# Optimization experiments

Hardware: AMD Instinct MI355X
Metric: run time of the kernel (lower is better)

Reference implementation:

```python
"""Hybrid streaming-encoder trunk: 4 post-norm (DeepNorm) layers with Hymba-style parallel head groups.

Each layer applies one combined input projection of the normalised stream. Its columns are partitioned among
  * stick-breaking attention (8 heads x 64; strictly causal; no softmax, no positional encoding),
  * a Conformer convolution module (GLU -> causal depthwise conv width 31 -> LayerNorm -> swish), 256 channels,
  * a short gated convolution (B * conv3(C * h)), 256 channels.
Each group output is RMS-normalised with a learned gain. The groups are concatenated and passed through one output
projection, then x <- LN(alpha*x + mix). A squared-ReLU MLP follows with x <- LN(alpha*x + mlp).
16 learned meta tokens are prepended before layer 0 and dropped at the end.

Inputs:  x (BATCH, SEQ, D_MODEL) float32 plus per-layer parameters stacked along a leading DEPTH axis.
Output:  (BATCH, SEQ, D_MODEL).
All mixers are frame-causal (conv: left padded; attention: key s < query t), which implies chunk-causality for
chunks of CHUNK frames.
"""
import jax, jax.numpy as jnp
from jax import lax

D_MODEL = 1024
BATCH = 16
SEQ = 2048
DEPTH = 4

N_META = 16
D_MIX = D_MODEL
SB_HEAD_DIM = 64
SB_WIDTH = D_MIX // 2
SB_HEADS = SB_WIDTH // SB_HEAD_DIM
CONF_WIDTH = D_MIX // 4
CONF_KERNEL = 31
SC_WIDTH = D_MIX - SB_WIDTH - CONF_WIDTH
SC_KERNEL = 3
D_IN = 3 * SB_WIDTH + 2 * CONF_WIDTH + 3 * SC_WIDTH
D_FF = 4 * D_MODEL
QBLOCK = 128
DEEPNORM_ALPHA = (2.0 * DEPTH) ** 0.25
DEEPNORM_BETA = (8.0 * DEPTH) ** -0.25
LN_EPS = 1e-5
RMS_EPS = 1e-6


def layer_norm(x, g, b):
    xf = x.astype(jnp.float32)
    mu = jnp.mean(xf, axis=-1, keepdims=True)
    var = jnp.mean(jnp.square(xf - mu), axis=-1, keepdims=True)
    out = (xf - mu) * lax.rsqrt(var + LN_EPS) * g.astype(jnp.float32) + b.astype(jnp.float32)
    return out.astype(x.dtype)


def rms_norm(x, g):
    xf = x.astype(jnp.float32)
    out = xf * lax.rsqrt(jnp.mean(jnp.square(xf), axis=-1, keepdims=True) + RMS_EPS) * g.astype(jnp.float32)
    return out.astype(x.dtype)


def causal_depthwise_conv(x, w):
    """x: (B, L, C), w: (K, C); y[t] = sum_k w[k] * x[t - (K-1) + k] (left zero padding)."""
    k_width, ch = w.shape
    return lax.conv_general_dilated(
        x, w[:, None, :].astype(x.dtype), window_strides=(1,), padding=[(k_width - 1, 0)],
        dimension_numbers=("NWC", "WIO", "NWC"), feature_group_count=ch)


def stick_breaking_attention(q, k, v):
    """q, k, v: (B, H, L, Dh). A[t,s] = beta[t,s] * prod_{s<j<t} (1 - beta[t,j]), beta = sigmoid(q.k/sqrt(d)), s < t.
    Swept in QBLOCK-query blocks; each block reads only the key prefix up to its last query."""
    bsz, n_heads, length, dh = q.shape
    n_blk = -(-length // QBLOCK)
    pad = ((0, 0), (0, 0), (0, n_blk * QBLOCK - length), (0, 0))
    q, k, v = jnp.pad(q, pad), jnp.pad(k, pad), jnp.pad(v, pad)
    scale = dh ** -0.5
    outs = []
    for i in range(n_blk):
        q0, kend = i * QBLOCK, (i + 1) * QBLOCK
        qb = q[:, :, q0:kend].astype(jnp.float32)
        kb = k[:, :, :kend].astype(jnp.float32)
        vb = v[:, :, :kend].astype(jnp.float32)
        z = jnp.einsum("bhtd,bhsd->bhts", qb, kb) * scale
        t_idx = q0 + jnp.arange(QBLOCK)[:, None]
        s_idx = jnp.arange(kend)[None, :]
        past = s_idx < t_idx
        log_keep = jnp.where(past, -jax.nn.softplus(z), 0.0)
        between = lax.cumsum(log_keep, axis=3, reverse=True) - log_keep
        log_a = jax.nn.log_sigmoid(z) + between
        a = jnp.where(past, jnp.exp(log_a), 0.0)
        outs.append(jnp.einsum("bhts,bhsd->bhtd", a, vb))
    o = jnp.concatenate(outs, axis=2)[:, :, :length]
    return o.astype(v.dtype)


def conformer_conv(u, w_dw, b_dw, ln_g, ln_b):
    """u: (B, L, 2*CONF_WIDTH) pointwise-projected input -> GLU -> causal depthwise conv -> LayerNorm -> swish."""
    a, gate = jnp.split(u, 2, axis=-1)
    h = a * jax.nn.sigmoid(gate)
    h = causal_depthwise_conv(h, w_dw) + b_dw.astype(h.dtype)
    h = layer_norm(h, ln_g, ln_b)
    return jax.nn.swish(h)


def short_gated_conv(u, w_dw):
    """u: (B, L, 3*SC_WIDTH) = [B, C, h]; returns B * conv3(C * h)."""
    b_gate, c_gate, h = jnp.split(u, 3, axis=-1)
    return b_gate * causal_depthwise_conv(c_gate * h, w_dw)


def hybrid_mixer(h, w_in, w_conf_dw, b_conf_dw, ln_conf_g, ln_conf_b, w_short_dw, g_mix, w_out):
    bsz, length, _ = h.shape
    u = h @ w_in
    q, k, v, conf_in, sc_in = jnp.split(
        u, [SB_WIDTH, 2 * SB_WIDTH, 3 * SB_WIDTH, 3 * SB_WIDTH + 2 * CONF_WIDTH], axis=-1)

    def to_heads(t):
        return t.reshape(bsz, length, SB_HEADS, SB_HEAD_DIM).transpose(0, 2, 1, 3)

    o_sb = stick_breaking_attention(to_heads(q), to_heads(k), to_heads(v))
    o_sb = o_sb.transpose(0, 2, 1, 3).reshape(bsz, length, SB_WIDTH)
    o_conf = conformer_conv(conf_in, w_conf_dw, b_conf_dw, ln_conf_g, ln_conf_b)
    o_sc = short_gated_conv(sc_in, w_short_dw)
    g_sb, g_conf, g_sc = jnp.split(g_mix, [SB_WIDTH, SB_WIDTH + CONF_WIDTH])
    y = jnp.concatenate([rms_norm(o_sb, g_sb), rms_norm(o_conf, g_conf), rms_norm(o_sc, g_sc)], axis=-1)
    return y @ w_out


def squared_relu_mlp(h, w1, w2):
    return jnp.square(jax.nn.relu(h @ w1)) @ w2


def setup_inputs(seed: int = 0) -> dict:
    key = jax.random.key(seed)
    ks = jax.random.split(key, 20)
    f32 = jnp.float32

    def nrm(k, shape, scale):
        return jax.random.normal(k, shape, f32) * scale

    return {
        "x": nrm(ks[0], (BATCH, SEQ, D_MODEL), 1.0),
        "meta_tokens": nrm(ks[1], (N_META, D_MODEL), 1.0),
        "ln_in_g": 1.0 + nrm(ks[2], (D_MODEL,), 0.01),
        "ln_in_b": nrm(ks[3], (D_MODEL,), 0.01),
        "w_in": nrm(ks[4], (DEPTH, D_MODEL, D_IN), D_MODEL ** -0.5),
        "w_conf_dw": nrm(ks[5], (DEPTH, CONF_KERNEL, CONF_WIDTH), CONF_KERNEL ** -0.5),
        "b_conf_dw": nrm(ks[6], (DEPTH, CONF_WIDTH), 0.01),
        "ln_conf_g": 1.0 + nrm(ks[7], (DEPTH, CONF_WIDTH), 0.01),
        "ln_conf_b": nrm(ks[8], (DEPTH, CONF_WIDTH), 0.01),
        "w_short_dw": nrm(ks[9], (DEPTH, SC_KERNEL, SC_WIDTH), SC_KERNEL ** -0.5),
        "g_mix": 1.0 + nrm(ks[10], (DEPTH, D_MIX), 0.01),
        "w_out": nrm(ks[11], (DEPTH, D_MIX, D_MODEL), D_MIX ** -0.5 * DEEPNORM_BETA),
        "ln_mix_g": 1.0 + nrm(ks[12], (DEPTH, D_MODEL), 0.01),
        "ln_mix_b": nrm(ks[13], (DEPTH, D_MODEL), 0.01),
        "w_ff1": nrm(ks[14], (DEPTH, D_MODEL, D_FF), D_MODEL ** -0.5),
        "w_ff2": nrm(ks[15], (DEPTH, D_FF, D_MODEL), D_FF ** -0.5 * DEEPNORM_BETA),
        "ln_ff_g": 1.0 + nrm(ks[16], (DEPTH, D_MODEL), 0.01),
        "ln_ff_b": nrm(ks[17], (DEPTH, D_MODEL), 0.01),
    }


def reference(x, meta_tokens, ln_in_g, ln_in_b, w_in, w_conf_dw, b_conf_dw, ln_conf_g, ln_conf_b,
              w_short_dw, g_mix, w_out, ln_mix_g, ln_mix_b, w_ff1, w_ff2, ln_ff_g, ln_ff_b):
    bsz = x.shape[0]
    meta = jnp.broadcast_to(meta_tokens[None].astype(x.dtype), (bsz, N_META, D_MODEL))
    h = layer_norm(jnp.concatenate([meta, x], axis=1), ln_in_g, ln_in_b)
    for l in range(DEPTH):
        mix = hybrid_mixer(h, w_in[l], w_conf_dw[l], b_conf_dw[l], ln_conf_g[l], ln_conf_b[l],
                           w_short_dw[l], g_mix[l], w_out[l])
        h = layer_norm(DEEPNORM_ALPHA * h + mix, ln_mix_g[l], ln_mix_b[l])
        ff = squared_relu_mlp(h, w_ff1[l], w_ff2[l])
        h = layer_norm(DEEPNORM_ALPHA * h + ff, ln_ff_g[l], ln_ff_b[l])
    return h[:, N_META:]
```

## Files before the change

kernel.hip:

```cpp
#include <hip/hip_runtime.h>
#include <hip/hip_cooperative_groups.h>
#include <cstdint>
#include <cstdio>
namespace cg = cooperative_groups;

#ifndef ONE_LAUNCH
#define ONE_LAUNCH 1
#endif

#define DEV __device__ __forceinline__
__device__ __forceinline__ int tid_() { int t = threadIdx.x; asm volatile("" : "+v"(t)); return t; }
typedef unsigned short bf16_t;
typedef short bf16x8 __attribute__((ext_vector_type(8)));
typedef float f32x4 __attribute__((ext_vector_type(4)));
typedef float f32x16 __attribute__((ext_vector_type(16)));

constexpr int D = 1024, NB = 16, SEQ = 2048, NMETA = 16;
constexpr int MX = NB * SEQ;
constexpr int MTOT = MX + NB * NMETA;
constexpr int DIN = 2816, DFF = 4096, DEPTH = 4;
constexpr float ALPHA = 1.681792830507429f;
constexpr float QSCALE = 0.125f * 1.4426950408889634f;
constexpr int NTHREADS = 512;
constexpr int LDS_BYTES = 131072;

struct Params {
    const float *x, *meta, *ln_in_g, *ln_in_b, *w_in, *w_conf_dw, *b_conf_dw, *ln_conf_g, *ln_conf_b, *w_short_dw, *g_mix,
        *w_out, *ln_mix_g, *ln_mix_b, *w_ff1, *w_ff2, *ln_ff_g, *ln_ff_b;
    float* out;
    bf16_t *wt_in, *wt_out, *wt_ff1, *wt_ff2, *hb, *u, *y, *hid;
    float* zmeta;
};

DEV unsigned pk_bf16(float lo, float hi) { unsigned r; asm("v_cvt_pk_bf16_f32 %0, %1, %2" : "=v"(r) : "v"(lo), "v"(hi)); return r; }
DEV float bflo(unsigned w) { return __uint_as_float(w << 16); }
DEV float bfhi(unsigned w) { return __uint_as_float(w & 0xffff0000u); }
DEV float wave_sum(float v) {
#pragma unroll
    for (int o = 32; o >= 1; o >>= 1) v += __shfl_xor(v, o);
    return v;
}
DEV float* zrow(const Params& p, int row) { return row < MX ? p.out + (size_t)row * D : p.zmeta + (size_t)(row - MX) * D; }
DEV int row_of(int b, int q) { return q < NMETA ? MX + b * NMETA + q : b * SEQ + (q - NMETA); }

DEV void transpose_unit(const float* __restrict__ W, bf16_t* __restrict__ Wt, int K, int N, int kt, int nt, float* tile) {
    const int tid = tid_();
    {
        const int kr = tid >> 3, nc = (tid & 7) * 8;
        const float* src = W + (size_t)(kt * 64 + kr) * N + nt * 64 + nc;
        const float4 a = *(const float4*)src, b = *(const float4*)(src + 4);
        float* t = tile + kr * 65 + nc;
        t[0] = a.x; t[1] = a.y; t[2] = a.z; t[3] = a.w; t[4] = b.x; t[5] = b.y; t[6] = b.z; t[7] = b.w;
    }
    __syncthreads();
    {
        const int n = tid >> 3, kc = (tid & 7) * 8;
        const float* t = tile + kc * 65 + n;
        uint4 w;
        w.x = pk_bf16(t[0], t[65]); w.y = pk_bf16(t[130], t[195]); w.z = pk_bf16(t[260], t[325]); w.w = pk_bf16(t[390], t[455]);
        *(uint4*)(Wt + (size_t)(nt * 64 + n) * K + kt * 64 + kc) = w;
    }
    __syncthreads();
}

DEV void ln_row_store(const float4 (&v)[4], const float* __restrict__ g, const float* __restrict__ b, bf16_t* dst, float* dstf, int lane) {
    float s = 0.f;
#pragma unroll
    for (int i = 0; i < 4; ++i) s += (v[i].x + v[i].y) + (v[i].z + v[i].w);
    const float mu = wave_sum(s) * (1.0f / D);
    float q = 0.f;
#pragma unroll
    for (int i = 0; i < 4; ++i) { const float a = v[i].x - mu, bb = v[i].y - mu, c = v[i].z - mu, d = v[i].w - mu; q += (a * a + bb * bb) + (c * c + d * d); }
    const float rstd = rsqrtf(wave_sum(q) * (1.0f / D) + 1e-5f);
#pragma unroll
    for (int i = 0; i < 4; ++i) {
        const int col = lane * 4 + 256 * i;
        const float4 gg = *(const float4*)(g + col), bb = *(const float4*)(b + col);
        float4 o;
        o.x = (v[i].x - mu) * rstd * gg.x + bb.x; o.y = (v[i].y - mu) * rstd * gg.y + bb.y;
        o.z = (v[i].z - mu) * rstd * gg.z + bb.z; o.w = (v[i].w - mu) * rstd * gg.w + bb.w;
        if (dst) { uint2 w; w.x = pk_bf16(o.x, o.y); w.y = pk_bf16(o.z, o.w); *(uint2*)(dst + col) = w; }
        if (dstf) *(float4*)(dstf + col) = o;
    }
}

DEV void prologue_phase(const Params& p, char* smem) {
    float* tile = (float*)smem;
    const int n_in = 16 * 44, n_out = 16 * 16, n_f1 = 16 * 64, n_f2 = 64 * 16;
    const int per_layer = n_in + n_out + n_f1 + n_f2;
    for (int u = blockIdx.x; u < per_layer * DEPTH; u += gridDim.x) {
        const int l = u / per_layer; int r = u % per_layer;
        if (r < n_in) { transpose_unit(p.w_in + (size_t)l * D * DIN, p.wt_in + (size_t)l * D * DIN, D, DIN, r / 44, r % 44, tile); continue; }
        r -= n_in;
        if (r < n_out) { transpose_unit(p.w_out + (size_t)l * D * D, p.wt_out + (size_t)l * D * D, D, D, r / 16, r % 16, tile); continue; }
        r -= n_out;
        if (r < n_f1) { transpose_unit(p.w_ff1 + (size_t)l * D * DFF, p.wt_ff1 + (size_t)l * D * DFF, D, DFF, r / 64, r % 64, tile); continue; }
        r -= n_f1;
        transpose_unit(p.w_ff2 + (size_t)l * D * DFF, p.wt_ff2 + (size_t)l * D * DFF, DFF, D, r / 16, r % 16, tile);
    }
    const int tid = tid_(), wid = tid >> 6, lane = tid & 63;
    for (int row = blockIdx.x * 8 + wid; row < MTOT; row += gridDim.x * 8) {
        const float* src = row < MX ? p.x + (size_t)row * D : p.meta + (size_t)((row - MX) & 15) * D;
        float4 v[4];
#pragma unroll
        for (int i = 0; i < 4; ++i) v[i] = *(const float4*)(src + lane * 4 + 256 * i);
        ln_row_store(v, p.ln_in_g, p.ln_in_b, p.hb + (size_t)row * D, nullptr, lane);
    }
}

DEV void ln_phase(const Params& p, const float* g, const float* b, bool final) {
    const int tid = tid_(), wid = tid >> 6, lane = tid & 63;
    for (int row = blockIdx.x * 8 + wid; row < MTOT; row += gridDim.x * 8) {
        float* src = zrow(p, row);
        float4 v[4];
#pragma unroll
        for (int i = 0; i < 4; ++i) v[i] = *(const float4*)(src + lane * 4 + 256 * i);
        if (final) { if (row < MX) ln_row_store(v, g, b, nullptr, src, lane); }
        else ln_row_store(v, g, b, p.hb + (size_t)row * D, nullptr, lane);
    }
}

#define PG8_LAS __attribute__((address_space(3)))
constexpr int BM = 256, BK = 64, HALF = 128, HTB = HALF * BK * 2, STAGE_BYTES = 8 * HTB;
DEV int lds_byte(int r, int c) { const int st = (r >> 4) * 2 + (c >> 5), rr = r & 15, cc = c & 31, ob = rr * 64 + cc * 2; return st * 1024 + (ob ^ (((ob >> 9) & 1) << 5)); }
DEV void stage_rc(int b, int& R, int& C) { const int st = b / 1024, sb = b % 1024, swz = sb ^ (((sb >> 9) & 1) << 5); R = (st >> 1) * 16 + swz / 64; C = (st & 1) * 32 + (swz % 64) / 2; }
DEV int perm32(int rho) { const int n = rho >> 4, i = rho & 15; return 8 * (i >> 2) + 4 * n + (i & 3); }
struct Unit { int pm, pn; };
struct Gemm { const bf16_t* A; const bf16_t* Bt; int M, N, K; };

struct Order {
    int nM, nN, nwg, G, c;
    DEV void init(int M, int N, int G_, int c_) { nM = M / BM; nN = N / BM; nwg = nM * nN; G = G_; c = c_; }
    DEV bool next(int i, Unit& u) const {
        const int L = i * G + c; if (L >= nwg) return false;
        const int nig = 8 * nN, gid = L / nig, fm = gid * 8, gsz = (nM - fm) < 8 ? (nM - fm) : 8;
        u.pm = fm + ((L % nig) % gsz); u.pn = (L % nig) / gsz; return true;
    }
    DEV void a_ready(const Unit&) const {}
    DEV void done(const Unit&) const {}
};

template <int MODE> struct Epi {
    static constexpr bool PERM = true, AFTER_DRAIN = false;
    bf16_t* ob;
    const bf16_t* hb;
    float* zx; float* zm;
    DEV void operator()(const f32x4 (&acc)[2][2][4][2], const Unit& u, int wr, int wc, int fr, int fq) const {
        const int row0 = u.pm * BM + wr * 64 + fr, col0 = u.pn * BM + wc * 32 + 8 * fq;
#pragma unroll
        for (int ai = 0; ai < 2; ++ai)
#pragma unroll
            for (int m = 0; m < 4; ++m) {
                const int row = row0 + ai * HALF + m * 16;
#pragma unroll
                for (int bj = 0; bj < 2; ++bj) {
                    const int col = col0 + bj * HALF;
                    f32x4 v0 = acc[ai][bj][m][0], v1 = acc[ai][bj][m][1];
                    if (MODE == 0) {
                        if (col < 512) { v0 = v0 * QSCALE; v1 = v1 * QSCALE; }
                        uint4 w; w.x = pk_bf16(v0[0], v0[1]); w.y = pk_bf16(v0[2], v0[3]); w.z = pk_bf16(v1[0], v1[1]); w.w = pk_bf16(v1[2], v1[3]);
                        *(uint4*)(ob + (size_t)row * DIN + col) = w;
                    } else if (MODE == 1) {
#pragma unroll
                        for (int k = 0; k < 4; ++k) { v0[k] = fmaxf(v0[k], 0.f); v1[k] = fmaxf(v1[k], 0.f); }
                        v0 = v0 * v0; v1 = v1 * v1;
                        uint4 w; w.x = pk_bf16(v0[0], v0[1]); w.y = pk_bf16(v0[2], v0[3]); w.z = pk_bf16(v1[0], v1[1]); w.w = pk_bf16(v1[2], v1[3]);
                        *(uint4*)(ob + (size_t)row * DFF + col) = w;
                    } else {
                        const uint4 hw = *(const uint4*)(hb + (size_t)row * D + col);
                        f32x4 o0, o1;
                        o0[0] = ALPHA * bflo(hw.x) + v0[0]; o0[1] = ALPHA * bfhi(hw.x) + v0[1]; o0[2] = ALPHA * bflo(hw.y) + v0[2]; o0[3] = ALPHA * bfhi(hw.y) + v0[3];
                        o1[0] = ALPHA * bflo(hw.z) + v1[0]; o1[1] = ALPHA * bfhi(hw.z) + v1[1]; o1[2] = ALPHA * bflo(hw.w) + v1[2]; o1[3] = ALPHA * bfhi(hw.w) + v1[3];
                        float* zr = (row < MX ? zx + (size_t)row * D : zm + (size_t)(row - MX) * D) + col;
                        *(f32x4*)zr = o0; *(f32x4*)(zr + 4) = o1;
                    }
                }
            }
    }
};

template <class Epi, class Sched, bool ALIGN_EPI = false, bool SP2 = false>
__device__ __forceinline__ void gemm_phase(PG8_LAS unsigned char* lds, const Gemm g, const Sched& S, const Epi& E) {
    const int tid = tid_(), wid = __builtin_amdgcn_readfirstlane(tid >> 6), lane = tid & 63, wr = wid >> 2, wc = wid & 3, fr = lane & 15, fq = lane >> 4;
    const int K = g.K, nt = K / BK;
    unsigned voffA[2], voffB[2];
#pragma unroll
    for (int i = 0; i < 2; ++i) { int R, C; stage_rc(tid * 16 + i * 8192, R, C); const int Rb = Epi::PERM ? ((R & ~31) + perm32(R & 31)) : R;
        voffA[i] = (unsigned)(R * K + C) * 2u; voffB[i] = (unsigned)(Rb * K + C) * 2u; }
    const size_t kstep = (size_t)(BK * 2);
    const size_t hstep = (size_t)HALF * K * 2;
    const size_t tstep = 2 * hstep;
    const unsigned ldsw = (unsigned)wid * 1024u;
    const int aoff = lds_byte(wr * 64 + fr, fq * 8), boff = lds_byte(wc * 32 + fr, fq * 8);
#define PG8_SA(b, h) (((b) * 2 + (h)) * HTB)
#define PG8_SB(b, h) ((4 + (b) * 2 + (h)) * HTB)
#define PG8_STAGE(bufoff, gbase, voff) do { _Pragma("unroll") for (int _i = 0; _i < 2; ++_i) \
        __builtin_amdgcn_global_load_lds((const unsigned*)((const char*)(gbase) + (voff)[_i]), (PG8_LAS unsigned*)(lds + (bufoff) + ldsw + _i * 8192), 16, 0, 0); } while (0)
#define PG8_LDA(dst, b, h) do { _Pragma("unroll") for (int m = 0; m < 4; ++m) _Pragma("unroll") for (int k = 0; k < 2; ++k) dst[m][k] = *(const PG8_LAS bf16x8*)(lds + PG8_SA(b, h) + aoff + m * 2048 + k * 1024); } while (0)
#define PG8_LDB(dst, b, h) do { _Pragma("unroll") for (int n = 0; n < 2; ++n) _Pragma("unroll") for (int k = 0; k < 2; ++k) dst[n][k] = *(const PG8_LAS bf16x8*)(lds + PG8_SB(b, h) + boff + n * 2048 + k * 1024); } while (0)
#define PG8_MMA(ai, bj, At, Bt) do { __builtin_amdgcn_s_setprio(1); _Pragma("unroll") for (int m = 0; m < 4; ++m) _Pragma("unroll") for (int n = 0; n < 2; ++n) _Pragma("unroll") for (int k = 0; k < 2; ++k) \
        acc[ai][bj][m][n] = __builtin_amdgcn_mfma_f32_16x16x32_bf16(Bt[n][k], At[m][k], acc[ai][bj][m][n], 0, 0, 0); __builtin_amdgcn_s_setprio(0); } while (0)
#define PG8_WAIT_V(n) asm volatile("s_waitcnt vmcnt(" #n ")" ::: "memory")
#define PG8_WAIT_L(n) asm volatile("s_waitcnt lgkmcnt(" #n ")" ::: "memory")
#define PG8_BAR __builtin_amdgcn_s_barrier()
#define PG8_SCHED __builtin_amdgcn_sched_barrier(0)
    Unit cur, nxt; int ui = 0;
    if (!S.next(0, cur)) return;
    f32x4 acc[2][2][4][2];
#pragma unroll
    for (int a = 0; a < 2; ++a)
#pragma unroll
        for (int b = 0; b < 2; ++b)
#pragma unroll
            for (int m = 0; m < 4; ++m)
#pragma unroll
                for (int n = 0; n < 2; ++n) acc[a][b][m][n] = (f32x4){0.f, 0.f, 0.f, 0.f};
    bf16x8 At[4][2], B0[2][2], B1[2][2];
    const char* cA = (const char*)g.A + (size_t)cur.pm * tstep; const char* cB = (const char*)g.Bt + (size_t)cur.pn * tstep;
    S.a_ready(cur);
    if constexpr (SP2) {
        PG8_STAGE(PG8_SB(0, 0), cB, voffB); PG8_STAGE(PG8_SB(0, 1), cB + hstep, voffB); PG8_STAGE(PG8_SA(0, 0), cA, voffA); PG8_STAGE(PG8_SA(0, 1), cA + hstep, voffA);
        if (wr == 1) PG8_BAR;
        PG8_WAIT_V(2); PG8_BAR;
        PG8_STAGE(PG8_SB(1, 0), cB + kstep, voffB); PG8_STAGE(PG8_SA(1, 0), cA + kstep, voffA); PG8_STAGE(PG8_SB(1, 1), cB + hstep + kstep, voffB);
        PG8_WAIT_V(6); PG8_BAR;
    } else {
        PG8_STAGE(PG8_SB(0, 0), cB, voffB); PG8_STAGE(PG8_SA(0, 0), cA, voffA); PG8_STAGE(PG8_SB(0, 1), cB + hstep, voffB); PG8_STAGE(PG8_SA(0, 1), cA + hstep, voffA);
        if (wr == 1) PG8_BAR;
        PG8_WAIT_V(4); PG8_BAR;
        PG8_STAGE(PG8_SB(1, 0), cB + kstep, voffB); PG8_STAGE(PG8_SA(1, 0), cA + kstep, voffA); PG8_STAGE(PG8_SB(1, 1), cB + hstep + kstep, voffB);
        PG8_WAIT_V(6); PG8_BAR;
    }
    for (;;) {
        const bool has_next = S.next(ui + 1, nxt);
        const char* nA = has_next ? (const char*)g.A + (size_t)nxt.pm * tstep : cA; const char* nB = has_next ? (const char*)g.Bt + (size_t)nxt.pn * tstep : cB;
        for (int t = 0; t < nt; t += 2) {
            const bool last = (t == nt - 2);
            const char* a1 = cA + (size_t)(t + 1) * kstep;
            const char* a2 = last ? nA : cA + (size_t)(t + 2) * kstep; const char* b2 = last ? nB : cB + (size_t)(t + 2) * kstep;
            const char* a3 = a2 + kstep; const char* b3 = b2 + kstep;
            if (last && has_next) S.a_ready(nxt);
            if constexpr (SP2) {
            PG8_LDB(B0, 0, 0); PG8_LDB(B1, 0, 1); PG8_SCHED; PG8_LDA(At, 0, 0); PG8_STAGE(PG8_SA(1, 1), a1 + hstep, voffA);
            PG8_WAIT_V(8); PG8_WAIT_L(0); PG8_BAR; PG8_MMA(0, 0, At, B0); PG8_MMA(0, 1, At, B1); PG8_BAR; PG8_SCHED;
            PG8_LDA(At, 0, 1); PG8_STAGE(PG8_SB(0, 0), b2, voffB); PG8_STAGE(PG8_SB(0, 1), b2 + hstep, voffB); PG8_STAGE(PG8_SA(0, 0), a2, voffA);
            PG8_WAIT_V(8); PG8_WAIT_L(0); PG8_BAR; PG8_MMA(1, 0, At, B0); PG8_MMA(1, 1, At, B1); PG8_BAR; PG8_SCHED;
            PG8_LDB(B0, 1, 0); PG8_LDB(B1, 1, 1); PG8_SCHED; PG8_LDA(At, 1, 0); PG8_STAGE(PG8_SA(0, 1), a2 + hstep, voffA);
            PG8_WAIT_V(8); PG8_WAIT_L(0); PG8_BAR; PG8_MMA(0, 0, At, B0); PG8_MMA(0, 1, At, B1); PG8_BAR; PG8_SCHED;
            PG8_LDA(At, 1, 1); PG8_STAGE(PG8_SB(1, 0), b3, voffB); PG8_STAGE(PG8_SB(1, 1), b3 + hstep, voffB); PG8_STAGE(PG8_SA(1, 0), a3, voffA);
            PG8_WAIT_V(8); PG8_WAIT_L(0); PG8_BAR; PG8_MMA(1, 0, At, B0); PG8_MMA(1, 1, At, B1); PG8_BAR; PG8_SCHED;
            } else {
            PG8_LDB(B0, 0, 0); PG8_SCHED; PG8_LDA(At, 0, 0); PG8_STAGE(PG8_SA(1, 1), a1 + hstep, voffA);
            PG8_WAIT_L(8); PG8_BAR; PG8_WAIT_L(0); PG8_MMA(0, 0, At, B0); PG8_BAR; PG8_SCHED;
            PG8_LDB(B1, 0, 1); PG8_STAGE(PG8_SB(0, 0), b2, voffB);
            PG8_BAR; PG8_WAIT_L(0); PG8_MMA(0, 1, At, B1); PG8_BAR;
            PG8_LDA(At, 0, 1); PG8_STAGE(PG8_SA(0, 0), a2, voffA);
            PG8_BAR; PG8_WAIT_L(0); PG8_MMA(1, 0, At, B0); PG8_BAR; PG8_SCHED;
            PG8_STAGE(PG8_SB(0, 1), b2 + hstep, voffB);
            PG8_WAIT_V(6); PG8_BAR; PG8_MMA(1, 1, At, B1); PG8_BAR;
            PG8_LDB(B0, 1, 0); PG8_SCHED; PG8_LDA(At, 1, 0); PG8_STAGE(PG8_SA(0, 1), a2 + hstep, voffA);
            PG8_WAIT_L(8); PG8_BAR; PG8_WAIT_L(0); PG8_MMA(0, 0, At, B0); PG8_BAR; PG8_SCHED;
            PG8_LDB(B1, 1, 1); PG8_STAGE(PG8_SB(1, 0), b3, voffB);
            PG8_BAR; PG8_WAIT_L(0); PG8_MMA(0, 1, At, B1); PG8_BAR;
            PG8_LDA(At, 1, 1); PG8_STAGE(PG8_SA(1, 0), a3, voffA);
            PG8_BAR; PG8_WAIT_L(0); PG8_MMA(1, 0, At, B0); PG8_BAR; PG8_SCHED;
            PG8_STAGE(PG8_SB(1, 1), b3 + hstep, voffB);
            PG8_WAIT_V(6); PG8_BAR; PG8_MMA(1, 1, At, B1); PG8_BAR;
            }
        }
        if constexpr (ALIGN_EPI) { if (wr == 0) PG8_BAR; }
        if constexpr (!Epi::AFTER_DRAIN) { E(acc, cur, wr, wc, fr, fq); S.done(cur); }
        if (!has_next) break;
#pragma unroll
        for (int a = 0; a < 2; ++a)
#pragma unroll
            for (int b = 0; b < 2; ++b)
#pragma unroll
                for (int m = 0; m < 4; ++m)
#pragma unroll
                    for (int n = 0; n < 2; ++n) acc[a][b][m][n] = (f32x4){0.f, 0.f, 0.f, 0.f};
        cur = nxt; cA = nA; cB = nB; ++ui;
        if constexpr (ALIGN_EPI) { if (wr == 1) PG8_BAR; }
    }
    PG8_WAIT_V(0);
    if constexpr (!ALIGN_EPI) { if (wr == 0) PG8_BAR; }
    PG8_BAR;
    if constexpr (Epi::AFTER_DRAIN) { E.fused(acc, cur, wr, wc, fr, fq, lds, wid, lane); S.done(cur); }
#undef PG8_SA
#undef PG8_SB
#undef PG8_STAGE
#undef PG8_LDA
#undef PG8_LDB
#undef PG8_MMA
#undef PG8_WAIT_V
#undef PG8_WAIT_L
#undef PG8_BAR
#undef PG8_SCHED
}

template <int MODE>
DEV void gemm_run(const Params& p, const bf16_t* A, const bf16_t* Bt, int N, int K, char* smem) {
    Gemm g; g.A = A; g.Bt = Bt; g.M = MTOT; g.N = N; g.K = K;
    Order S; S.init(MTOT, N, gridDim.x, blockIdx.x);
    Epi<MODE> E; E.ob = MODE == 0 ? p.u : p.hid; E.hb = p.hb; E.zx = p.out; E.zm = p.zmeta;
    gemm_phase<Epi<MODE>, Order, true, true>((PG8_LAS unsigned char*)smem, g, S, E);
    __syncthreads();
}

DEV float softplus2(float z) {
    const float e = __builtin_amdgcn_exp2f(-fabsf(z));
    return fmaxf(z, 0.f) + __builtin_amdgcn_logf(1.0f + e);
}

constexpr int KS_STRIDE = 72;
constexpr int VT_STRIDE = 68;

constexpr int VT2_STRIDE = 36;
constexpr float EXIT_THRESH = 80.f;

DEV void attn_tile(const Params& p, int layer, int b, int p0, char* smem) {
    const int tid = tid_(), wid = tid >> 6, lane = tid & 63, ln = lane & 31, hh = lane >> 5;
    const int h = wid;
    bf16_t* Vt = (bf16_t*)smem + wid * (64 * VT2_STRIDE);
    float* ssq = (float*)(smem + 8 * 64 * VT2_STRIDE * 2);
    bf16x8 qf[4];
    {
        const bf16_t* qrow = p.u + (size_t)(b * SEQ + p0 + ln) * DIN + h * 64 + 8 * hh;
#pragma unroll
        for (int s = 0; s < 4; ++s) qf[s] = *(const bf16x8*)(qrow + 16 * s);
    }
    f32x16 o0 = {}, o1 = {};
    float c = 0.f;
    const int kp = lane & 15, dc = lane >> 4;
    uint4 kr[4], vr[4];
    auto load_sub = [&](int st) {
        int rk, rv0;
        if (st >= 0) { rk = b * SEQ + st * 32 + ln; rv0 = b * SEQ + st * 32 + 2 * kp; }
        else { rk = ln < NMETA ? row_of(b, ln) : -1; rv0 = 2 * kp < NMETA ? row_of(b, 2 * kp) : -1; }
        if (rk >= 0) {
            const bf16_t* kptr = p.u + (size_t)rk * DIN + 512 + h * 64 + 8 * hh;
#pragma unroll
            for (int s = 0; s < 4; ++s) kr[s] = *(const uint4*)(kptr + 16 * s);
        } else {
#pragma unroll
            for (int s = 0; s < 4; ++s) kr[s] = make_uint4(0, 0, 0, 0);
        }
        if (rv0 >= 0) {
            const bf16_t* vp = p.u + (size_t)rv0 * DIN + 1024 + h * 64 + 16 * dc;
            vr[0] = *(const uint4*)vp; vr[1] = *(const uint4*)(vp + 8); vr[2] = *(const uint4*)(vp + DIN); vr[3] = *(const uint4*)(vp + DIN + 8);
        } else {
#pragma unroll
            for (int s = 0; s < 4; ++s) vr[s] = make_uint4(0, 0, 0, 0);
        }
    };
    load_sub(p0 >> 5);
    for (int st = p0 >> 5; st >= -1; --st) {
        {
            unsigned* vt = (unsigned*)Vt + (16 * dc) * (VT2_STRIDE / 2) + kp;
            const unsigned a[8] = {vr[0].x, vr[0].y, vr[0].z, vr[0].w, vr[1].x, vr[1].y, vr[1].z, vr[1].w};
            const unsigned bq[8] = {vr[2].x, vr[2].y, vr[2].z, vr[2].w, vr[3].x, vr[3].y, vr[3].z, vr[3].w};
#pragma unroll
            for (int i = 0; i < 8; ++i) {
                vt[(2 * i) * (VT2_STRIDE / 2)] = (a[i] & 0xffffu) | (bq[i] << 16);
                vt[(2 * i + 1) * (VT2_STRIDE / 2)] = (a[i] >> 16) | (bq[i] & 0xffff0000u);
            }
        }
        union { uint4 u; bf16x8 v; } kf[4];
#pragma unroll
        for (int s = 0; s < 4; ++s) kf[s].u = kr[s];
        if (st > -1) load_sub(st - 1);
        __builtin_amdgcn_wave_barrier();
        f32x16 z = {};
#pragma unroll
        for (int s = 0; s < 4; ++s) z = __builtin_amdgcn_mfma_f32_32x32x16_bf16(kf[s].v, qf[s], z, 0, 0, 0);
        const bool masked = (st < 0) || (st * 32 == p0);
        const int lim = st < 0 ? NMETA : ln;
        float sp[16];
        if (masked) {
#pragma unroll
            for (int r = 0; r < 16; ++r) { const int kk = 8 * (r >> 2) + 4 * hh + (r & 3); sp[r] = kk < lim ? softplus2(z[r]) : 0.f; }
        } else {
#pragma unroll
            for (int r = 0; r < 16; ++r) sp[r] = softplus2(z[r]);
        }
        float G[4], PG[4];
#pragma unroll
        for (int j = 0; j < 4; ++j) { G[j] = (sp[4 * j] + sp[4 * j + 1]) + (sp[4 * j + 2] + sp[4 * j + 3]); PG[j] = __shfl_xor(G[j], 32); }
        float stt = 0.f, a[16];
#pragma unroll
        for (int j = 3; j >= 0; --j) {
            float run = stt + c + (hh == 0 ? PG[j] : 0.f);
#pragma unroll
            for (int i = 3; i >= 0; --i) {
                const int r = 4 * j + i;
                run += sp[r];
                a[r] = __builtin_amdgcn_exp2f(z[r] - run);
            }
            stt += G[j] + PG[j];
        }
        if (masked) {
#pragma unroll
            for (int r = 0; r < 16; ++r) { const int kk = 8 * (r >> 2) + 4 * hh + (r & 3); a[r] = kk < lim ? a[r] : 0.f; }
        }
        c += stt;
#pragma unroll
        for (int m = 0; m < 2; ++m) {
            union { bf16x8 v; unsigned w[4]; } af;
            af.w[0] = pk_bf16(a[8 * m + 0], a[8 * m + 1]); af.w[1] = pk_bf16(a[8 * m + 2], a[8 * m + 3]);
            af.w[2] = pk_bf16(a[8 * m + 4], a[8 * m + 5]); af.w[3] = pk_bf16(a[8 * m + 6], a[8 * m + 7]);
            union { bf16x8 v; uint2 d[2]; } v0, v1;
            const bf16_t* vb = Vt + ln * VT2_STRIDE + 16 * m + 4 * hh;
            v0.d[0] = *(const uint2*)vb; v0.d[1] = *(const uint2*)(vb + 8);
            v1.d[0] = *(const uint2*)(vb + 32 * VT2_STRIDE); v1.d[1] = *(const uint2*)(vb + 32 * VT2_STRIDE + 8);
            o0 = __builtin_amdgcn_mfma_f32_32x32x16_bf16(v0.v, af.v, o0, 0, 0, 0);
            o1 = __builtin_amdgcn_mfma_f32_32x32x16_bf16(v1.v, af.v, o1, 0, 0, 0);
        }
        __builtin_amdgcn_wave_barrier();
        if (__ballot(c < EXIT_THRESH) == 0) break;
    }
    {
        float ss = 0.f;
#pragma unroll
        for (int r = 0; r < 16; ++r) ss += o0[r] * o0[r] + o1[r] * o1[r];
        ss += __shfl_xor(ss, 32);
        if (hh == 0) ssq[wid * 32 + ln] = ss;
        __syncthreads();
        float tot = 0.f;
#pragma unroll
        for (int w = 0; w < 8; ++w) tot += ssq[w * 32 + ln];
        const float rn = rsqrtf(tot * (1.0f / 512.0f) + 1e-6f);
        const float* g = p.g_mix + (size_t)layer * D + h * 64 + 4 * hh;
        bf16_t* orow = p.y + (size_t)(b * SEQ + p0 + ln) * D + h * 64 + 4 * hh;
#pragma unroll
        for (int j = 0; j < 4; ++j) {
            const float4 g0 = *(const float4*)(g + 8 * j), g1 = *(const float4*)(g + 32 + 8 * j);
            uint2 w; w.x = pk_bf16(o0[4 * j] * rn * g0.x, o0[4 * j + 1] * rn * g0.y); w.y = pk_bf16(o0[4 * j + 2] * rn * g0.z, o0[4 * j + 3] * rn * g0.w);
            *(uint2*)(orow + 8 * j) = w;
            w.x = pk_bf16(o1[4 * j] * rn * g1.x, o1[4 * j + 1] * rn * g1.y); w.y = pk_bf16(o1[4 * j + 2] * rn * g1.z, o1[4 * j + 3] * rn * g1.w);
            *(uint2*)(orow + 32 + 8 * j) = w;
        }
    }
    __syncthreads();
}

DEV void attn_meta_unit(const Params& p, int b, int h, char* smem) {
    float* qs = (float*)smem;
    float* ks = qs + 1024;
    float* vs = ks + 16 * 65;
    float* zs = vs + 1024;
    const int tid = tid_();
    for (int i = tid; i < 16 * 64; i += NTHREADS) {
        const int t = i >> 6, d = i & 63;
        const bf16_t* r = p.u + (size_t)(MX + b * NMETA + t) * DIN + h * 64 + d;
        qs[t * 64 + d] = __uint_as_float((unsigned)r[0] << 16);
        ks[t * 65 + d] = __uint_as_float((unsigned)r[512] << 16);
        vs[t * 64 + d] = __uint_as_float((unsigned)r[1024] << 16);
    }
    __syncthreads();
    if (tid < 256) {
        const int t = tid >> 4, s = tid & 15;
        float acc = 0.f;
        for (int d = 0; d < 64; ++d) acc += qs[t * 64 + d] * ks[s * 65 + d];
        zs[tid] = acc;
    }
    __syncthreads();
    {
        const int t = tid >> 5, d0 = (tid & 31) * 2;
        float c = 0.f, oa = 0.f, ob = 0.f;
        for (int s = t - 1; s >= 0; --s) {
            const float z = zs[t * 16 + s];
            c += softplus2(z);
            const float a = __builtin_amdgcn_exp2f(z - c);
            oa += a * vs[s * 64 + d0]; ob += a * vs[s * 64 + d0 + 1];
        }
        *(unsigned*)(p.y + (size_t)(MX + b * NMETA + t) * D + h * 64 + d0) = pk_bf16(oa, ob);
    }
    __syncthreads();
}

DEV float sigmoidf_(float v) { return 1.0f / (1.0f + __expf(-v)); }

DEV void post_unit(const Params& p, int layer, int b, int q0, int T, bool norm_attn, char* smem) {
    float* hc = (float*)smem;
    float* cv = hc + 62 * 256;
    const int tid = tid_(), wid = tid >> 6, lane = tid & 63;
    for (int i = tid; i < 62 * 32; i += NTHREADS) {
        const int r = i >> 5, c8 = (i & 31) * 8;
        const int q = q0 - 30 + r;
        float o[8];
        if (q >= 0 && r < T + 30) {
            const bf16_t* src = p.u + (size_t)row_of(b, q) * DIN + 1536 + c8;
            const uint4 a = *(const uint4*)src, g = *(const uint4*)(src + 256);
            o[0] = bflo(a.x) * sigmoidf_(bflo(g.x)); o[1] = bfhi(a.x) * sigmoidf_(bfhi(g.x));
            o[2] = bflo(a.y) * sigmoidf_(bflo(g.y)); o[3] = bfhi(a.y) * sigmoidf_(bfhi(g.y));
            o[4] = bflo(a.z) * sigmoidf_(bflo(g.z)); o[5] = bfhi(a.z) * sigmoidf_(bfhi(g.z));
            o[6] = bflo(a.w) * sigmoidf_(bflo(g.w)); o[7] = bfhi(a.w) * sigmoidf_(bfhi(g.w));
        } else {
#pragma unroll
            for (int k = 0; k < 8; ++k) o[k] = 0.f;
        }
        *(float4*)(hc + r * 256 + c8) = make_float4(o[0], o[1], o[2], o[3]);
        *(float4*)(hc + r * 256 + c8 + 4) = make_float4(o[4], o[5], o[6], o[7]);
    }
    __syncthreads();
    {
        const int ch = tid & 255, half = tid >> 8;
        const float* wdw = p.w_conf_dw + (size_t)layer * 31 * 256 + ch;
        float w[31];
#pragma unroll
        for (int k = 0; k < 31; ++k) w[k] = wdw[k * 256];
        const float bias = p.b_conf_dw[layer * 256 + ch];
        float acc[16];
#pragma unroll
        for (int i = 0; i < 16; ++i) acc[i] = bias;
        const float* src = hc + (half * 16) * 256 + ch;
#pragma unroll
        for (int j = 0; j < 46; ++j) {
            const float v = src[j * 256];
#pragma unroll
            for (int i = 0; i < 16; ++i) if (j - i >= 0 && j - i <= 30) acc[i] += w[j - i] * v;
        }
#pragma unroll
        for (int i = 0; i < 16; ++i) cv[(half * 16 + i) * 256 + ch] = acc[i];
    }
    __syncthreads();
    const float* gmix = p.g_mix + (size_t)layer * D;
    for (int i = wid; i < T; i += 8) {
        const int q = q0 + i, row = row_of(b, q);
        bf16_t* yrow = p.y + (size_t)row * D;
        {
            const int c0 = lane * 4;
            const float4 v = *(const float4*)(cv + i * 256 + c0);
            const float mu = wave_sum((v.x + v.y) + (v.z + v.w)) * (1.0f / 256.0f);
            const float dx = v.x - mu, dy = v.y - mu, dz = v.z - mu, dw = v.w - mu;
            const float rstd = rsqrtf(wave_sum((dx * dx + dy * dy) + (dz * dz + dw * dw)) * (1.0f / 256.0f) + 1e-5f);
            const float4 g = *(const float4*)(p.ln_conf_g + layer * 256 + c0), bb = *(const float4*)(p.ln_conf_b + layer * 256 + c0);
            float t0 = dx * rstd * g.x + bb.x, t1 = dy * rstd * g.y + bb.y, t2 = dz * rstd * g.z + bb.z, t3 = dw * rstd * g.w + bb.w;
            t0 *= sigmoidf_(t0); t1 *= sigmoidf_(t1); t2 *= sigmoidf_(t2); t3 *= sigmoidf_(t3);
            const float r = rsqrtf(wave_sum((t0 * t0 + t1 * t1) + (t2 * t2 + t3 * t3)) * (1.0f / 256.0f) + 1e-6f);
            const float4 gm = *(const float4*)(gmix + 512 + c0);
            uint2 w; w.x = pk_bf16(t0 * r * gm.x, t1 * r * gm.y); w.y = pk_bf16(t2 * r * gm.z, t3 * r * gm.w);
            *(uint2*)(yrow + 512 + c0) = w;
        }
        {
            const int c0 = lane * 4;
            float s0 = 0.f, s1 = 0.f, s2 = 0.f, s3 = 0.f;
#pragma unroll
            for (int k = 0; k < 3; ++k) {
                const int qq = q - 2 + k;
                if (qq >= 0) {
                    const bf16_t* src = p.u + (size_t)row_of(b, qq) * DIN + 2304 + c0;
                    const uint2 cg_ = *(const uint2*)src, hv = *(const uint2*)(src + 256);
                    const float4 wk = *(const float4*)(p.w_short_dw + (size_t)layer * 3 * 256 + k * 256 + c0);
                    s0 += wk.x * bflo(cg_.x) * bflo(hv.x); s1 += wk.y * bfhi(cg_.x) * bfhi(hv.x);
                    s2 += wk.z * bflo(cg_.y) * bflo(hv.y); s3 += wk.w * bfhi(cg_.y) * bfhi(hv.y);
                }
            }
            const uint2 bg = *(const uint2*)(p.u + (size_t)row * DIN + 2048 + c0);
            s0 *= bflo(bg.x); s1 *= bfhi(bg.x); s2 *= bflo(bg.y); s3 *= bfhi(bg.y);
            const float r = rsqrtf(wave_sum((s0 * s0 + s1 * s1) + (s2 * s2 + s3 * s3)) * (1.0f / 256.0f) + 1e-6f);
            const float4 gm = *(const float4*)(gmix + 768 + c0);
            uint2 w; w.x = pk_bf16(s0 * r * gm.x, s1 * r * gm.y); w.y = pk_bf16(s2 * r * gm.z, s3 * r * gm.w);
            *(uint2*)(yrow + 768 + c0) = w;
        }
        if (norm_attn) {
            const int c0 = lane * 8;
            const uint4 ov = *(const uint4*)(yrow + c0);
            float f[8] = {bflo(ov.x), bfhi(ov.x), bflo(ov.y), bfhi(ov.y), bflo(ov.z), bfhi(ov.z), bflo(ov.w), bfhi(ov.w)};
            float ss = 0.f;
#pragma unroll
            for (int k = 0; k < 8; ++k) ss += f[k] * f[k];
            const float r = rsqrtf(wave_sum(ss) * (1.0f / 512.0f) + 1e-6f);
            const float4 g0 = *(const float4*)(gmix + c0), g1 = *(const float4*)(gmix + c0 + 4);
            uint4 w;
            w.x = pk_bf16(f[0] * r * g0.x, f[1] * r * g0.y); w.y = pk_bf16(f[2] * r * g0.z, f[3] * r * g0.w);
            w.z = pk_bf16(f[4] * r * g1.x, f[5] * r * g1.y); w.w = pk_bf16(f[6] * r * g1.z, f[7] * r * g1.w);
            *(uint4*)(yrow + c0) = w;
        }
    }
    __syncthreads();
}

DEV void mixer_phase(const Params& p, int layer, char* smem) {
    const int nx = NB * (SEQ / 32), ntot = nx + NB;
    for (int u = blockIdx.x; u < ntot; u += gridDim.x) {
        if (u < nx) {
            const int b = u / (SEQ / 32), p0 = (u % (SEQ / 32)) * 32;
            attn_tile(p, layer, b, p0, smem);
            post_unit(p, layer, b, NMETA + p0, 32, false, smem);
        } else {
            const int b = u - nx;
            for (int h = 0; h < 8; ++h) attn_meta_unit(p, b, h, smem);
            post_unit(p, layer, b, 0, NMETA, true, smem);
        }
    }
}

constexpr int NPHASE = 1 + DEPTH * 7;

DEV void run_phase(const Params& p, int ph, char* smem) {
#ifdef TESTP
    const int l = (ph - 1) / 7, s = TESTP;
    if (TESTP == 8) { prologue_phase(p, smem); return; }
#else
    if (ph == 0) { prologue_phase(p, smem); return; }
    const int l = (ph - 1) / 7, s = (ph - 1) % 7;
#endif
    switch (s) {
        case 0: gemm_run<0>(p, p.hb, p.wt_in + (size_t)l * D * DIN, DIN, D, smem); break;
        case 1: mixer_phase(p, l, smem); break;
        case 2: gemm_run<2>(p, p.y, p.wt_out + (size_t)l * D * D, D, D, smem); break;
        case 3: ln_phase(p, p.ln_mix_g + l * D, p.ln_mix_b + l * D, false); break;
        case 4: gemm_run<1>(p, p.hb, p.wt_ff1 + (size_t)l * D * DFF, DFF, D, smem); break;
        case 5: gemm_run<2>(p, p.hid, p.wt_ff2 + (size_t)l * D * DFF, D, DFF, smem); break;
        default: ln_phase(p, p.ln_ff_g + l * D, p.ln_ff_b + l * D, l == DEPTH - 1); break;
    }
}

__global__ void __launch_bounds__(NTHREADS, 2) mega(Params p, int ph_begin, int ph_end) {
    extern __shared__ __attribute__((aligned(16))) char smem[];
    cg::grid_group grid = cg::this_grid();
    for (int ph = ph_begin; ph < ph_end; ++ph) {
        run_phase(p, ph, smem);
        if (ph + 1 < ph_end) grid.sync();
    }
}

extern "C" void kernel_launch(void* const* d_in, const int* in_sizes, int n_in, void* d_out, int out_size, void* d_ws, size_t ws_size,
                              hipStream_t stream) {
    static int grid_blocks = 0;
    if (!grid_blocks) {
        int dev = 0, cus = 0, per_cu = 0;
        hipGetDevice(&dev);
        hipDeviceGetAttribute(&cus, hipDeviceAttributeMultiprocessorCount, dev);
        hipFuncSetAttribute((const void*)mega, hipFuncAttributeMaxDynamicSharedMemorySize, LDS_BYTES);
        hipOccupancyMaxActiveBlocksPerMultiprocessor(&per_cu, mega, NTHREADS, LDS_BYTES);
        if (per_cu < 1) per_cu = 1;
        grid_blocks = cus * (per_cu > 1 ? 1 : per_cu);
    }
    Params p{};
    const float* const* in = (const float* const*)d_in;
    p.x = in[0]; p.meta = in[1]; p.ln_in_g = in[2]; p.ln_in_b = in[3]; p.w_in = in[4]; p.w_conf_dw = in[5]; p.b_conf_dw = in[6];
    p.ln_conf_g = in[7]; p.ln_conf_b = in[8]; p.w_short_dw = in[9]; p.g_mix = in[10]; p.w_out = in[11]; p.ln_mix_g = in[12];
    p.ln_mix_b = in[13]; p.w_ff1 = in[14]; p.w_ff2 = in[15]; p.ln_ff_g = in[16]; p.ln_ff_b = in[17];
    p.out = (float*)d_out;
    char* ws = (char*)d_ws;
    size_t off = 0;
    auto take = [&](size_t bytes) { char* r = ws + off; off += (bytes + 255) & ~(size_t)255; return r; };
    p.wt_in = (bf16_t*)take((size_t)DEPTH * D * DIN * 2);
    p.wt_out = (bf16_t*)take((size_t)DEPTH * D * D * 2);
    p.wt_ff1 = (bf16_t*)take((size_t)DEPTH * D * DFF * 2);
    p.wt_ff2 = (bf16_t*)take((size_t)DEPTH * D * DFF * 2);
    p.hb = (bf16_t*)take((size_t)MTOT * D * 2);
    p.zmeta = (float*)take((size_t)NB * NMETA * D * 4);
    p.hid = (bf16_t*)take((size_t)MTOT * DFF * 2);
    p.u = p.hid;
    p.y = p.hid + (size_t)MTOT * DIN;
    if (off > ws_size) { fprintf(stderr, "workspace too small: need %zu have %zu\n", off, ws_size); return; }
#if ONE_LAUNCH
    int b = 0, e = NPHASE;
    void* args[] = {&p, &b, &e};
    hipError_t err = hipLaunchCooperativeKernel((const void*)mega, dim3(grid_blocks), dim3(NTHREADS), args, LDS_BYTES, stream);
    if (err != hipSuccess) fprintf(stderr, "cooperative launch failed: %s (grid %d)\n", hipGetErrorString(err), grid_blocks);
#else
    for (int ph = 0; ph < NPHASE; ++ph) {
        int b = ph, e = ph + 1;
        void* args[] = {&p, &b, &e};
        hipError_t err = hipLaunchCooperativeKernel((const void*)mega, dim3(grid_blocks), dim3(NTHREADS), args, LDS_BYTES, stream);
        if (err != hipSuccess) fprintf(stderr, "launch failed: %s\n", hipGetErrorString(err));
    }
#endif
}
```

Measured before the change: 5.435 ms.

## Compute batch-invariant meta-token rows once and split GEMMs into aligned main plus side

The 16 prepended meta tokens are the same for every batch element and are strictly causal, so their rows depend only on the meta parameters. The change keeps one shared copy of those 16 rows instead of 16 per-batch copies, and remaps row indexing, attention and the mixer units to use it. The main GEMMs now cover only the tile-aligned sequence rows. A new small MFMA-based side GEMM, split over K across waves and reduced in shared memory, handles the 16 meta rows after the main GEMM, which may add a short serial tail per GEMM phase. An optional PROBE_DUP timing hook is also added but is off by default.

```diff
diff --git a/kernel.hip b/kernel.hip
--- a/kernel.hip
+++ b/kernel.hip
@@ -17,7 +17,7 @@
 
 constexpr int D = 1024, NB = 16, SEQ = 2048, NMETA = 16;
 constexpr int MX = NB * SEQ;
-constexpr int MTOT = MX + NB * NMETA;
+constexpr int MTOT = MX + NMETA;
 constexpr int DIN = 2816, DFF = 4096, DEPTH = 4;
 constexpr float ALPHA = 1.681792830507429f;
 constexpr float QSCALE = 0.125f * 1.4426950408889634f;
@@ -41,7 +41,7 @@
     return v;
 }
 DEV float* zrow(const Params& p, int row) { return row < MX ? p.out + (size_t)row * D : p.zmeta + (size_t)(row - MX) * D; }
-DEV int row_of(int b, int q) { return q < NMETA ? MX + b * NMETA + q : b * SEQ + (q - NMETA); }
+DEV int row_of(int b, int q) { return q < NMETA ? MX + q : b * SEQ + (q - NMETA); }
 
 DEV void transpose_unit(const float* __restrict__ W, bf16_t* __restrict__ Wt, int K, int N, int kt, int nt, float* tile) {
     const int tid = tid_();
@@ -100,7 +100,7 @@
     }
     const int tid = tid_(), wid = tid >> 6, lane = tid & 63;
     for (int row = blockIdx.x * 8 + wid; row < MTOT; row += gridDim.x * 8) {
-        const float* src = row < MX ? p.x + (size_t)row * D : p.meta + (size_t)((row - MX) & 15) * D;
+        const float* src = row < MX ? p.x + (size_t)row * D : p.meta + (size_t)(row - MX) * D;
         float4 v[4];
 #pragma unroll
         for (int i = 0; i < 4; ++i) v[i] = *(const float4*)(src + lane * 4 + 256 * i);
@@ -299,12 +299,55 @@
 }
 
 template <int MODE>
+DEV void side_gemm(const Params& p, const bf16_t* A, const bf16_t* Bt, int N, int K, char* smem) {
+    const int tid = tid_(), wid = tid >> 6, lane = tid & 63, fr = lane & 15, fq = lane >> 4;
+    f32x4* red = (f32x4*)smem;
+    const int ntile = N / 16, G = gridDim.x, kw = K / 8;
+    for (int j = G - 1 - (int)blockIdx.x; j < ntile; j += G) {
+        const bf16_t* ap = A + (size_t)fr * K + wid * kw + 8 * fq;
+        const bf16_t* bp = Bt + (size_t)(j * 16 + fr) * K + wid * kw + 8 * fq;
+        f32x4 acc = {0.f, 0.f, 0.f, 0.f};
+#pragma unroll 4
+        for (int k = 0; k < kw; k += 32) {
+            const bf16x8 a = *(const bf16x8*)(ap + k), b = *(const bf16x8*)(bp + k);
+            acc = __builtin_amdgcn_mfma_f32_16x16x32_bf16(b, a, acc, 0, 0, 0);
+        }
+        red[wid * 64 + lane] = acc;
+        __syncthreads();
+        if (wid == 0) {
+            f32x4 v = red[lane];
+#pragma unroll
+            for (int w = 1; w < 8; ++w) v += red[w * 64 + lane];
+            const int row = MX + fr, col = j * 16 + 4 * fq;
+            if (MODE == 0) {
+                if (col < 512) v = v * QSCALE;
+                uint2 w; w.x = pk_bf16(v[0], v[1]); w.y = pk_bf16(v[2], v[3]);
+                *(uint2*)(p.u + (size_t)row * DIN + col) = w;
+            } else if (MODE == 1) {
+#pragma unroll
+                for (int k = 0; k < 4; ++k) v[k] = fmaxf(v[k], 0.f);
+                v = v * v;
+                uint2 w; w.x = pk_bf16(v[0], v[1]); w.y = pk_bf16(v[2], v[3]);
+                *(uint2*)(p.hid + (size_t)row * DFF + col) = w;
+            } else {
+                const uint2 hw = *(const uint2*)(p.hb + (size_t)row * D + col);
+                f32x4 o;
+                o[0] = ALPHA * bflo(hw.x) + v[0]; o[1] = ALPHA * bfhi(hw.x) + v[1]; o[2] = ALPHA * bflo(hw.y) + v[2]; o[3] = ALPHA * bfhi(hw.y) + v[3];
+                *(f32x4*)(p.zmeta + (size_t)fr * D + col) = o;
+            }
+        }
+        __syncthreads();
+    }
+}
+
+template <int MODE>
 DEV void gemm_run(const Params& p, const bf16_t* A, const bf16_t* Bt, int N, int K, char* smem) {
-    Gemm g; g.A = A; g.Bt = Bt; g.M = MTOT; g.N = N; g.K = K;
-    Order S; S.init(MTOT, N, gridDim.x, blockIdx.x);
+    Gemm g; g.A = A; g.Bt = Bt; g.M = MX; g.N = N; g.K = K;
+    Order S; S.init(MX, N, gridDim.x, blockIdx.x);
     Epi<MODE> E; E.ob = MODE == 0 ? p.u : p.hid; E.hb = p.hb; E.zx = p.out; E.zm = p.zmeta;
     gemm_phase<Epi<MODE>, Order, true, true>((PG8_LAS unsigned char*)smem, g, S, E);
     __syncthreads();
+    side_gemm<MODE>(p, A + (size_t)MX * K, Bt, N, K, smem);
 }
 
 DEV float softplus2(float z) {
@@ -443,7 +486,7 @@
     __syncthreads();
 }
 
-DEV void attn_meta_unit(const Params& p, int b, int h, char* smem) {
+DEV void attn_meta_unit(const Params& p, int h, char* smem) {
     float* qs = (float*)smem;
     float* ks = qs + 1024;
     float* vs = ks + 16 * 65;
@@ -451,7 +494,7 @@
     const int tid = tid_();
     for (int i = tid; i < 16 * 64; i += NTHREADS) {
         const int t = i >> 6, d = i & 63;
-        const bf16_t* r = p.u + (size_t)(MX + b * NMETA + t) * DIN + h * 64 + d;
+        const bf16_t* r = p.u + (size_t)(MX + t) * DIN + h * 64 + d;
         qs[t * 64 + d] = __uint_as_float((unsigned)r[0] << 16);
         ks[t * 65 + d] = __uint_as_float((unsigned)r[512] << 16);
         vs[t * 64 + d] = __uint_as_float((unsigned)r[1024] << 16);
@@ -473,7 +516,7 @@
             const float a = __builtin_amdgcn_exp2f(z - c);
             oa += a * vs[s * 64 + d0]; ob += a * vs[s * 64 + d0 + 1];
         }
-        *(unsigned*)(p.y + (size_t)(MX + b * NMETA + t) * D + h * 64 + d0) = pk_bf16(oa, ob);
+        *(unsigned*)(p.y + (size_t)(MX + t) * D + h * 64 + d0) = pk_bf16(oa, ob);
     }
     __syncthreads();
 }
@@ -582,16 +625,15 @@
 }
 
 DEV void mixer_phase(const Params& p, int layer, char* smem) {
-    const int nx = NB * (SEQ / 32), ntot = nx + NB;
+    const int nx = NB * (SEQ / 32), ntot = nx + 1;
     for (int u = blockIdx.x; u < ntot; u += gridDim.x) {
         if (u < nx) {
             const int b = u / (SEQ / 32), p0 = (u % (SEQ / 32)) * 32;
             attn_tile(p, layer, b, p0, smem);
             post_unit(p, layer, b, NMETA + p0, 32, false, smem);
         } else {
-            const int b = u - nx;
-            for (int h = 0; h < 8; ++h) attn_meta_unit(p, b, h, smem);
-            post_unit(p, layer, b, 0, NMETA, true, smem);
+            for (int h = 0; h < 8; ++h) attn_meta_unit(p, h, smem);
+            post_unit(p, layer, 0, 0, NMETA, true, smem);
         }
     }
 }
@@ -622,6 +664,9 @@
     cg::grid_group grid = cg::this_grid();
     for (int ph = ph_begin; ph < ph_end; ++ph) {
         run_phase(p, ph, smem);
+#ifdef PROBE_DUP
+        if (ph > 0 && (ph - 1) % 7 == PROBE_DUP) { grid.sync(); run_phase(p, ph, smem); }
+#endif
         if (ph + 1 < ph_end) grid.sync();
     }
 }
@@ -652,7 +697,7 @@
     p.wt_ff1 = (bf16_t*)take((size_t)DEPTH * D * DFF * 2);
     p.wt_ff2 = (bf16_t*)take((size_t)DEPTH * D * DFF * 2);
     p.hb = (bf16_t*)take((size_t)MTOT * D * 2);
-    p.zmeta = (float*)take((size_t)NB * NMETA * D * 4);
+    p.zmeta = (float*)take((size_t)NMETA * D * 4);
     p.hid = (bf16_t*)take((size_t)MTOT * DFF * 2);
     p.u = p.hid;
     p.y = p.hid + (size_t)MTOT * DIN;
```

New measurement: 4.933 ms. 9.2% less time.
